# Performance work log

Hardware: AMD Instinct MI355X
Metric: run time of the kernel (lower is better)

The kernel has to match this reference:

```python
import jax, jax.numpy as jnp
from jax import lax
import numpy as np

D_MODEL = 1024
BATCH = 8
SEQ = 8192
DEPTH = 2
DEC_BATCH = 16
DEC_SEQ = 4096

GRID_W = 64
N_BRANCH = 3

NA_HEADS = 8
NA_HEAD_DIM = 64
NA_WIDTH = NA_HEADS * NA_HEAD_DIM
NA_WIN_ROWS = 8
NA_WIN_COLS = 16
NA_COL_BLOCK = 16
NA_KEY_COLS = 2 * NA_COL_BLOCK
NA_RPB_ROWS = 2 * NA_WIN_ROWS - 1
NA_RPB_COLS = 2 * NA_WIN_COLS - 1

MLA_HEADS = 8
MLA_NOPE = 64
MLA_ROPE = 32
MLA_QK = MLA_NOPE + MLA_ROPE
MLA_V = 64
MLA_WIDTH = MLA_HEADS * MLA_V
MLA_Q_RANK = 256
MLA_KV_RANK = 128
MLA_Q_BLOCK = 128
ROPE_THETA = 10000.0

RW_HEADS = 8
RW_HEAD_DIM = 64
RW_WIDTH = RW_HEADS * RW_HEAD_DIM
RW_DECAY_RANK = 64
RW_A_RANK = 64
RW_G_RANK = 128
RW_LN_EPS = 64e-5
RW_IN = 3 * RW_WIDTH + 2 * RW_DECAY_RANK + 2 * RW_A_RANK + RW_G_RANK
RW_SPLITS = (RW_WIDTH, 2 * RW_WIDTH, 3 * RW_WIDTH, 3 * RW_WIDTH + 2 * RW_DECAY_RANK, 3 * RW_WIDTH + 2 * RW_DECAY_RANK + 2 * RW_A_RANK)

D_FF = ((8 * D_MODEL // 3 + 255) // 256) * 256

IN_SIZES = (NA_WIDTH, NA_WIDTH, NA_WIDTH, MLA_Q_RANK, MLA_KV_RANK, MLA_ROPE, RW_IN, N_BRANCH * D_MODEL)
D_IN = sum(IN_SIZES)
IN_SPLITS = tuple(int(s) for s in np.cumsum(IN_SIZES)[:-1])
NORM_EPS = 1e-6


def rms_norm(x, g):
    xf = x.astype(jnp.float32)
    y = xf * lax.rsqrt(jnp.mean(xf * xf, axis=-1, keepdims=True) + NORM_EPS)
    return (y * g.astype(jnp.float32)).astype(x.dtype)


def axial_rope(seq_len):
    t = jnp.arange(seq_len, dtype=jnp.int32)
    row = (t // GRID_W).astype(jnp.float32)
    col = (t % GRID_W).astype(jnp.float32)
    n_freq = MLA_ROPE // 4
    inv_freq = ROPE_THETA ** (-jnp.arange(n_freq, dtype=jnp.float32) / n_freq)
    ang = jnp.concatenate([row[:, None] * inv_freq, col[:, None] * inv_freq], axis=-1)
    return jnp.cos(ang), jnp.sin(ang)


def apply_rope(x, cos, sin):
    half = x.shape[-1] // 2
    xf = x.astype(jnp.float32)
    x1, x2 = xf[..., :half], xf[..., half:]
    c = cos[None, :, None, :]
    s = sin[None, :, None, :]
    return jnp.concatenate([x1 * c - x2 * s, x1 * s + x2 * c], axis=-1).astype(x.dtype)


def neighbourhood_attention(q, k, v, rpb):
    b, L, h, dh = q.shape
    rows = L // GRID_W
    wr = min(NA_WIN_ROWS, rows)
    ncb = GRID_W // NA_COL_BLOCK
    qg = q.reshape(b, rows, ncb, NA_COL_BLOCK, h, dh)
    kg = k.reshape(b, rows, GRID_W, h, dh)
    vg = v.reshape(b, rows, GRID_W, h, dh)
    j = np.arange(ncb)
    kc_start = np.clip(j * NA_COL_BLOCK - NA_WIN_COLS // 2, 0, GRID_W - NA_KEY_COLS)
    key_cols = kc_start[:, None] + np.arange(NA_KEY_COLS)[None, :]
    q_cols = j[:, None] * NA_COL_BLOCK + np.arange(NA_COL_BLOCK)[None, :]
    win_start = np.clip(q_cols - NA_WIN_COLS // 2, 0, GRID_W - NA_WIN_COLS)
    kc = key_cols[:, None, :]
    col_ok = (kc >= win_start[:, :, None]) & (kc < win_start[:, :, None] + NA_WIN_COLS)
    dc_idx = np.clip(kc - q_cols[:, :, None] + NA_WIN_COLS - 1, 0, NA_RPB_COLS - 1)
    col_bias = rpb.astype(jnp.float32)[:, :, dc_idx]
    col_mask = jnp.asarray(col_ok)[None, None, :, :, None, :]
    scale = dh ** -0.5

    def one_row(r):
        rs = jnp.clip(r - wr // 2, 0, rows - wr)
        k_rows = lax.dynamic_slice_in_dim(kg, rs, wr, axis=1)
        v_rows = lax.dynamic_slice_in_dim(vg, rs, wr, axis=1)
        k_blk = k_rows[:, :, key_cols]
        v_blk = v_rows[:, :, key_cols]
        q_row = lax.dynamic_index_in_dim(qg, r, axis=1, keepdims=False)
        s = jnp.einsum('bjqhd,bwjkhd->bhjqwk', q_row, k_blk, preferred_element_type=jnp.float32) * scale
        dr_idx = rs + jnp.arange(wr) - r + NA_WIN_ROWS - 1
        bias = jnp.transpose(jnp.take(col_bias, dr_idx, axis=1), (0, 2, 3, 1, 4))
        s = jnp.where(col_mask, s + bias[None], -jnp.inf)
        p = jax.nn.softmax(s.reshape(b, h, ncb, NA_COL_BLOCK, wr * NA_KEY_COLS), axis=-1)
        p = p.reshape(s.shape).astype(v.dtype)
        o = jnp.einsum('bhjqwk,bwjkhd->bjqhd', p, v_blk)
        return o.reshape(b, GRID_W, h * dh)

    out = lax.map(one_row, jnp.arange(rows))
    return jnp.transpose(out, (1, 0, 2, 3)).reshape(b, L, h * dh)


def mla_attention(cq, ckv, kr, cq_norm, ckv_norm, w_uq, w_ukv, q_norm, k_norm, cos, sin):
    b, L, _ = cq.shape
    q = (rms_norm(cq, cq_norm) @ w_uq).reshape(b, L, MLA_HEADS, MLA_QK)
    kv = (rms_norm(ckv, ckv_norm) @ w_ukv).reshape(b, L, MLA_HEADS, MLA_NOPE + MLA_V)
    k_nope, v = kv[..., :MLA_NOPE], kv[..., MLA_NOPE:]
    k = jnp.concatenate([k_nope, jnp.broadcast_to(kr[:, :, None, :], (b, L, MLA_HEADS, MLA_ROPE))], axis=-1)
    q = rms_norm(q, q_norm)
    k = rms_norm(k, k_norm)
    q = jnp.concatenate([q[..., :MLA_NOPE], apply_rope(q[..., MLA_NOPE:], cos, sin)], axis=-1)
    k = jnp.concatenate([k[..., :MLA_NOPE], apply_rope(k[..., MLA_NOPE:], cos, sin)], axis=-1)
    nblk = L // MLA_Q_BLOCK
    qb = jnp.transpose(q.reshape(b, nblk, MLA_Q_BLOCK, MLA_HEADS, MLA_QK), (1, 0, 2, 3, 4))
    scale = MLA_QK ** -0.5

    def one_block(qi):
        s = jnp.einsum('bqhd,bkhd->bhqk', qi, k, preferred_element_type=jnp.float32) * scale
        p = jax.nn.softmax(s, axis=-1).astype(v.dtype)
        return jnp.einsum('bhqk,bkhd->bqhd', p, v)

    o = lax.map(one_block, qb)
    return jnp.transpose(o, (1, 0, 2, 3, 4)).reshape(b, L, MLA_WIDTH)


def centred_shift(p):
    prev = jnp.pad(p[:, :-1], ((0, 0), (1, 0), (0, 0)))
    nxt = jnp.pad(p[:, 1:], ((0, 0), (0, 1), (0, 0)))
    return 0.5 * (prev + nxt)


def to_heads(t):
    return t.reshape(t.shape[:-1] + (RW_HEADS, RW_HEAD_DIM))


def rwkv7_scan(r, w, k, v, kk, a, reverse):
    b, L, h, n = r.shape

    def step(S, inp):
        r_t, w_t, k_t, v_t, kk_t, a_t = inp
        s_kk = jnp.einsum('bhvk,bhk->bhv', S, kk_t)
        S = S * w_t[:, :, None, :] - s_kk[..., None] * (kk_t * a_t)[:, :, None, :] + v_t[..., None] * k_t[:, :, None, :]
        return S, jnp.einsum('bhvk,bhk->bhv', S, r_t)

    xs = tuple(jnp.moveaxis(t, 1, 0) for t in (r, w, k, v, kk, a))
    s0 = jnp.zeros((b, h, n, n), jnp.float32)
    _, ys = lax.scan(step, s0, xs, reverse=reverse)
    return jnp.moveaxis(ys, 0, 1)


def rwkv7_mix(p, mu, w0, w_up, a0, a_up, g_up, k_k, k_a, r_k, ln_w, ln_b):
    f32 = jnp.float32
    b, L, _ = p.shape
    p = p.astype(f32)
    p = p + mu.astype(f32) * (centred_shift(p) - p)
    r, k, v, wd, ad, gd = jnp.split(p, RW_SPLITS, axis=-1)
    wd = jnp.tanh(wd).reshape(b, L, 2, RW_DECAY_RANK)
    ad = ad.reshape(b, L, 2, RW_A_RANK)
    w_raw = w0.astype(f32) + jnp.einsum('bldr,drc->bldc', wd, w_up.astype(f32))
    decay = jnp.exp(-jnp.exp(-jax.nn.softplus(-w_raw) - 0.5))
    a = jax.nn.sigmoid(a0.astype(f32) + jnp.einsum('bldr,drc->bldc', ad, a_up.astype(f32)))
    g = jax.nn.sigmoid(gd) @ g_up.astype(f32)
    kk = to_heads(k * k_k.astype(f32))
    kk = kk * lax.rsqrt(jnp.sum(kk * kk, axis=-1, keepdims=True) + 1e-12)
    kd = k[:, :, None, :] * (1.0 + (a - 1.0) * k_a.astype(f32))
    rh, vh = to_heads(r), to_heads(v)
    y = (rwkv7_scan(rh, to_heads(decay[:, :, 0]), to_heads(kd[:, :, 0]), vh, kk, to_heads(a[:, :, 0]), False)
         + rwkv7_scan(rh, to_heads(decay[:, :, 1]), to_heads(kd[:, :, 1]), vh, kk, to_heads(a[:, :, 1]), True))
    mean = jnp.mean(y, axis=-1, keepdims=True)
    var = jnp.mean(jnp.square(y - mean), axis=-1, keepdims=True)
    y = ((y - mean) * lax.rsqrt(var + RW_LN_EPS)).reshape(b, L, RW_WIDTH) * ln_w.astype(f32) + ln_b.astype(f32)
    bonus = jnp.sum(rh[:, :, None] * to_heads(kd) * r_k.astype(f32), axis=(2, -1))
    y = y + (bonus[..., None] * vh).reshape(b, L, RW_WIDTH)
    return y * g


def encoder_trunk(x, norm1_g, w_in, b_gate, na_q_norm, na_k_norm, na_rpb, na_proj,
                  mla_cq_norm, mla_ckv_norm, mla_w_uq, mla_w_ukv, mla_q_norm, mla_k_norm, mla_proj,
                  rw_mu, rw_w0, rw_w_up, rw_a0, rw_a_up, rw_g_up, rw_k_k, rw_k_a, rw_r_k, rw_ln_w, rw_ln_b, rw_proj,
                  w_out, norm2_g, ffn_w_gate, ffn_w_up, ffn_w_down):
    b, L, d = x.shape
    cos, sin = axial_rope(L)
    for l in range(DEPTH):
        h = rms_norm(x, norm1_g[l])
        proj = h @ w_in[l]
        qa, ka, va, cq, ckv, kr, rw_cols, gate_in = jnp.split(proj, IN_SPLITS, axis=-1)
        qa = rms_norm(qa.reshape(b, L, NA_HEADS, NA_HEAD_DIM), na_q_norm[l])
        ka = rms_norm(ka.reshape(b, L, NA_HEADS, NA_HEAD_DIM), na_k_norm[l])
        va = va.reshape(b, L, NA_HEADS, NA_HEAD_DIM)
        y_a = neighbourhood_attention(qa, ka, va, na_rpb[l]) @ na_proj[l]
        y_b = mla_attention(cq, ckv, kr, mla_cq_norm[l], mla_ckv_norm[l], mla_w_uq[l], mla_w_ukv[l],
                            mla_q_norm[l], mla_k_norm[l], cos, sin) @ mla_proj[l]
        y_c = rwkv7_mix(rw_cols, rw_mu[l], rw_w0[l], rw_w_up[l], rw_a0[l], rw_a_up[l], rw_g_up[l],
                        rw_k_k[l], rw_k_a[l], rw_r_k[l], rw_ln_w[l], rw_ln_b[l]).astype(x.dtype) @ rw_proj[l]
        gates = jax.nn.sigmoid((gate_in + b_gate[l]).astype(jnp.float32)).astype(x.dtype).reshape(b, L, N_BRANCH, d)
        mixed = gates[:, :, 0] * y_a + gates[:, :, 1] * y_b + gates[:, :, 2] * y_c
        x = x + mixed @ w_out[l]
        h2 = rms_norm(x, norm2_g[l])
        x = x + (jax.nn.silu(h2 @ ffn_w_gate[l]) * (h2 @ ffn_w_up[l])) @ ffn_w_down[l]
    return x


def setup_inputs(seed: int = 0) -> dict:
    key = jax.random.key(seed)
    ks = iter(jax.random.split(key, 48))

    def nrm(shape, scale):
        return scale * jax.random.normal(next(ks), shape, dtype=jnp.float32)

    def gain(shape):
# ... rest of the reference not shown
```

## Files before the change

kernel.hip:

```cpp
#include <hip/hip_runtime.h>
#include <hip/hip_cooperative_groups.h>
#include <cstdio>
#include <cstdint>
namespace cg = cooperative_groups;
namespace pg8 {
#define PG8_LAS __attribute__((address_space(3)))
typedef unsigned short bf16_t;
typedef short bf16x8 __attribute__((ext_vector_type(8)));
typedef float f32x4 __attribute__((ext_vector_type(4)));
typedef unsigned u32x4 __attribute__((ext_vector_type(4)));
constexpr int BM = 256, BK = 64, HALF = 128, HTB = HALF * BK * 2  , STAGE_BYTES = 8 * HTB, NXCD = 8, WGM = 8;

__host__ __device__ __forceinline__ int lds_byte(int r, int c) { const int st = (r >> 4) * 2 + (c >> 5), rr = r & 15, cc = c & 31, ob = rr * 64 + cc * 2; return st * 1024 + (ob ^ (((ob >> 9) & 1) << 5)); }
__host__ __device__ __forceinline__ void stage_rc(int b, int& R, int& C) { const int st = b / 1024, sb = b % 1024, swz = sb ^ (((sb >> 9) & 1) << 5); R = (st >> 1) * 16 + swz / 64; C = (st & 1) * 32 + (swz % 64) / 2; }
__host__ __device__ __forceinline__ int perm32(int rho) { const int n = rho >> 4, i = rho & 15; return 8 * (i >> 2) + 4 * n + (i & 3); }

struct Unit { int pm, pn; };
struct Gemm { const bf16_t* A; const bf16_t* Bt; int M, N, K; };

struct StaticOrder {
    int nM, nN, nwg, G, c;
    __host__ __device__ void init(int M, int N, int G_, int c_) { nM = M / BM; nN = N / BM; nwg = nM * nN; G = G_; c = c_; }
    __host__ __device__ bool next(int i, Unit& u) const {
        const long L = (long)i * G + c; if (L >= nwg) return false;
// ... 301 lines not shown
        v4u o; o.x = pk2(s[0 * 33], s[1 * 33]); o.y = pk2(s[2 * 33], s[3 * 33]); o.z = pk2(s[4 * 33], s[5 * 33]); o.w = pk2(s[6 * 33], s[7 * 33]);
        const int nn = n0 + n; const int drow = mode ? ((nn >> 7) * 256 + row_off + (nn & 127)) : (row_off + nn);
        *(v4u*)(WT + (size_t)drow * ldt + koff + k0 + 8 * c) = o; }
    asm volatile("s_waitcnt lgkmcnt(0)" ::: "memory");
}
__device__ __forceinline__ void transpose_job(const float* W, int ldw, int K, int N, bf16* WT, int ldt, int koff, int row_off, int mode, LAS float* scr, int gw, int ngw, int lane) {
    const int nitems = (K / 64) * (N / 32);
    for (int it = gw; it < nitems; it += ngw) transpose_item(W, ldw, N, WT, ldt, koff, row_off, mode, scr, it, lane);
}
__device__ __forceinline__ void zero_bytes(unsigned char* p, size_t nbytes, size_t gtid, size_t ngt) {
    const v4u z = {0u, 0u, 0u, 0u};
    for (size_t i = gtid; i < nbytes / 16; i += ngt) ((v4u*)p)[i] = z;
}

__device__ __forceinline__ void phase_norm(const float* x, const float* g, bf16* hb, int Tg, int gw, int ngw, int lane) {
    for (int t = gw; t < Tg; t += ngw) {
        const f32x4* xr = (const f32x4*)(x + (size_t)t * DM) + lane; f32x4 v[4]; float s = 0.f;
#pragma unroll
        for (int j = 0; j < 4; ++j) { v[j] = xr[64 * j]; s += (v[j].x * v[j].x + v[j].y * v[j].y) + (v[j].z * v[j].z + v[j].w * v[j].w); }
        const float inv = rsqrtf(wave_sum(s) * (1.f / DM) + NEPS);
        v2u* o8 = (v2u*)(hb + (size_t)t * DM) + lane;
#pragma unroll
        for (int j = 0; j < 4; ++j) { const f32x4 gg = ((const f32x4*)g)[lane + 64 * j]; v2u o; o.x = pk2(v[j].x * inv * gg.x, v[j].y * inv * gg.y); o.y = pk2(v[j].z * inv * gg.z, v[j].w * inv * gg.w); o8[64 * j] = o; }
    }
}

__device__ __forceinline__ void phase_post_proj(CP pp, int l, bf16* proj, bf16* mla_a, bf16* rw_a, _Float16* rs, _Float16* ktmp, size_t asz, int Tg, int L, int gw, int ngw, int lane) {
    const float* gq = pp->in[5] + l * 64; const float* gk = pp->in[6] + l * 64;
    const float* gcq = pp->in[9] + l * 256; const float* gckv = pp->in[10] + l * 128;
    const float* mu = pp->in[16] + l * 1920; const float* kkw = pp->in[22] + l * 512;
    for (int t = gw; t < Tg; t += ngw) {
        bf16* row = proj + (size_t)t * DPROJ; const int tpos = t % L;
        {
            const int gi = 8 * (lane & 7);
            v4u qv = *(const v4u*)(row + 8 * lane); float f[8]; UNPACK8(qv, f); float ss = 0.f;
#pragma unroll
            for (int i = 0; i < 8; ++i) ss += f[i] * f[i];
            float inv = rsqrtf(sum8(ss) * (1.f / 64.f) + NEPS) * NA_QS;
#pragma unroll
            for (int i = 0; i < 8; ++i) f[i] = f[i] * inv * gq[gi + i];
            PACK8(qv, f); *(v4u*)(row + 8 * lane) = qv;
            v4u kv = *(const v4u*)(row + C_KA + 8 * lane); UNPACK8(kv, f); ss = 0.f;
#pragma unroll
            for (int i = 0; i < 8; ++i) ss += f[i] * f[i];
            inv = rsqrtf(sum8(ss) * (1.f / 64.f) + NEPS);
#pragma unroll
            for (int i = 0; i < 8; ++i) f[i] = f[i] * inv * gk[gi + i];
            PACK8(kv, f); *(v4u*)(row + C_KA + 8 * lane) = kv;
        }
        {
            const v2u cv = *(const v2u*)(row + C_CQ + 4 * lane); float a0 = bflo(cv.x), a1 = bfhi(cv.x), a2 = bflo(cv.y), a3 = bfhi(cv.y);
            float inv = rsqrtf(wave_sum(a0 * a0 + a1 * a1 + a2 * a2 + a3 * a3) * (1.f / 256.f) + NEPS);
            const f32x4 gg = *(const f32x4*)(gcq + 4 * lane); v2u o; o.x = pk2(a0 * inv * gg.x, a1 * inv * gg.y); o.y = pk2(a2 * inv * gg.z, a3 * inv * gg.w);
            *(v2u*)(mla_a + (size_t)t * 384 + 4 * lane) = o;
            const unsigned kvv = *(const unsigned*)(row + C_CKV + 2 * lane); a0 = bflo(kvv); a1 = bfhi(kvv);
            inv = rsqrtf(wave_sum(a0 * a0 + a1 * a1) * (1.f / 128.f) + NEPS);
            *(unsigned*)(mla_a + (size_t)t * 384 + 256 + 2 * lane) = pk2(a0 * inv * gckv[2 * lane], a1 * inv * gckv[2 * lane + 1]);
        }
        const bool hasp = tpos > 0, hasn = tpos < L - 1;
#pragma unroll
        for (int it = 0; it < 4; ++it) {
            const int c0 = (it * 64 + lane) * 8;
            if (it < 3 || lane < 48) {
                const bf16* src = row + C_RW + c0; float pc[8], pp[8], pn[8];
                { const v4u v = *(const v4u*)src; UNPACK8(v, pc); }
                if (hasp) { const v4u v = *(const v4u*)(src - DPROJ); UNPACK8(v, pp); } else {
#pragma unroll
                    for (int i = 0; i < 8; ++i) pp[i] = 0.f; }
                if (hasn) { const v4u v = *(const v4u*)(src + DPROJ); UNPACK8(v, pn); } else {
#pragma unroll
                    for (int i = 0; i < 8; ++i) pn[i] = 0.f; }
#pragma unroll
                for (int i = 0; i < 8; ++i) pc[i] = pc[i] + mu[c0 + i] * (0.5f * (pp[i] + pn[i]) - pc[i]);
                if (it == 0) { h8 o;
#pragma unroll
                    for (int i = 0; i < 8; ++i) o[i] = (_Float16)pc[i];
                    *(h8*)(rs + (size_t)t * 512 + c0) = o; }
                else if (it == 1) { const int c = c0 - 512; h8 o; float kk[8]; float ss = 0.f;
#pragma unroll
                    for (int i = 0; i < 8; ++i) { o[i] = (_Float16)pc[i]; kk[i] = pc[i] * kkw[c + i]; ss += kk[i] * kk[i]; }
                    *(h8*)(ktmp + (size_t)t * 512 + c) = o;
                    const float inv = rsqrtf(sum8(ss) + 1e-12f);
#pragma unroll
                    for (int i = 0; i < 8; ++i) o[i] = (_Float16)(kk[i] * inv);
                    *(h8*)(rs + 2 * asz + (size_t)t * 512 + c) = o; }
                else if (it == 2) { const int c = c0 - 1024; h8 o;
// ... 7 lines not shown
            }
        }
    }
}

__device__ __forceinline__ void phase_mla_post(CP pp, int l, bf16* mraw, const bf16* proj, bf16* mk, int Tg, int L, int gw, int ngw, int lane) {
    const float* gq = pp->in[13] + l * 96; const float* gk = pp->in[14] + l * 96;
    const float gqn = gq[lane], gkn = gk[lane], gqr = lane < 32 ? gq[64 + lane] : 0.f, gkr = lane < 32 ? gk[64 + lane] : 0.f;
    const int fi = lane & 7; const float invf = __expf(-(float)fi * (9.210340371976184f / 8.f));
    for (int t = gw; t < Tg; t += ngw) {
        const int tpos = t % L; const float pos = (float)(((lane & 15) < 8) ? (tpos >> 6) : (tpos & 63));
        float rev = pos * invf * 0.15915494309189535f; rev -= floorf(rev);
        const float cs = __builtin_amdgcn_cosf(rev), sn = __builtin_amdgcn_sinf(rev);
        bf16* mrow = mraw + (size_t)t * 1792; bf16* krow = mk + (size_t)t * 768;
        const float krv = lane < 32 ? bf2f(proj[(size_t)t * DPROJ + C_KR + lane]) : 0.f;
#pragma unroll 2
        for (int h = 0; h < 8; ++h) {
            {   float qn = bf2f(mrow[h * 96 + lane]); float qr = lane < 32 ? bf2f(mrow[h * 96 + 64 + lane]) : 0.f;
                const float inv = rsqrtf(wave_sum(qn * qn + qr * qr) * (1.f / 96.f) + NEPS);
                qn = qn * inv * gqn; qr = qr * inv * gqr;
                const float pr = __shfl_xor(qr, 16);
                const float ro = (lane < 16) ? (qr * cs - pr * sn) : (pr * sn + qr * cs);
                mrow[h * 96 + lane] = f2bf(qn * MLA_QS); if (lane < 32) mrow[h * 96 + 64 + lane] = f2bf(ro * MLA_QS); }
            {   float kn = bf2f(mrow[768 + h * 128 + lane]); float kr = krv;
                const float inv = rsqrtf(wave_sum(kn * kn + kr * kr) * (1.f / 96.f) + NEPS);
                kn = kn * inv * gkn; kr = kr * inv * gkr;
                const float pr = __shfl_xor(kr, 16);
                const float ro = (lane < 16) ? (kr * cs - pr * sn) : (pr * sn + kr * cs);
                krow[h * 96 + lane] = f2bf(kn); if (lane < 32) krow[h * 96 + 64 + lane] = f2bf(ro); }
        }
    }
}

__device__ __forceinline__ void phase_rw_post(CP pp, int l, const _Float16* rs, size_t asz, const bf16* yfb, bf16* yc, int Tg, int gw, int ngw, int lane) {
    const float* lnw = pp->in[25] + l * 512 + 8 * lane; const float* lnb = pp->in[26] + l * 512 + 8 * lane; const float* rk = pp->in[24] + l * 512 + 8 * lane;
    for (int t = gw; t < Tg; t += ngw) {
        const size_t o = (size_t)t * 512 + 8 * lane; float y[8], f[8];
        { const v4u a = *(const v4u*)(yfb + o); const v4u b = *(const v4u*)(yfb + asz + o); UNPACK8(a, y); UNPACK8(b, f); }
        float s = 0.f;
// ... 76 lines not shown
            t = d1.zw * vv2; t = a1.zw * ns2 + t; S[3] = S[3] * w1.zw + t;
            f2 qd = S[0] * r0.xy; qd = S[1] * r0.zw + qd; qd = S[2] * r1.xy + qd; qd = S[3] * r1.zw + qd;
            yv[jj] = red8(qd.x + qd.y);
        }
            if (ko == 0) {
#pragma unroll
                for (int jj = 0; jj < 4; ++jj) pyc[ystep * (j0 + jj)] = f2bf(yv[jj]); }
        }
        if (c + 1 < NC) SCAN_PUT(SBUF - cur);
        __syncthreads();
    }
#undef SCAN_PUT
}

constexpr int MKP = 208, MVP = 144, MBUF = 64 * MKP + 64 * MVP;
__device__ __forceinline__ void mla_unit(int u, int L, const bf16* mraw, const bf16* mk, bf16* yb, LAS unsigned char* lds) {
    const int tid = ltid(), lane = tid & 63, w = tid >> 6, q32 = lane & 31, hi = lane >> 5;
    const int nqb = L >> 8, qb = u % nqb, sh = u / nqb, h = sh & 7, s = sh >> 3;
    const size_t base = (size_t)s * L; const int NT = L >> 6;
    const size_t qtok = base + qb * 256 + w * 32 + q32;
    bf16x8 qf[6];
#pragma unroll
    for (int ks = 0; ks < 6; ++ks) qf[ks] = *(const bf16x8*)(mraw + qtok * 1792 + h * 96 + ks * 16 + hi * 8);
    const int kkey0 = tid / 12, kch0 = tid % 12, kkey1 = (tid + 512) / 12, kch1 = (tid + 512) % 12; const bool k2 = tid < 256;
    const bf16* ks0 = mk + (base + kkey0) * 768 + h * 96 + kch0 * 8; const bf16* ks1 = mk + (base + kkey1) * 768 + h * 96 + kch1 * 8;
    const int vkey = tid >> 3, vch = tid & 7;
    const bf16* vs = mraw + (base + vkey) * 1792 + 768 + h * 128 + 64 + vch * 8;
    const int kd0 = kkey0 * MKP + kch0 * 16, kd1 = kkey1 * MKP + kch1 * 16, vd = 64 * MKP + vkey * MVP + vch * 16;
    v4u rk0, rk1 = {0u, 0u, 0u, 0u}, rv;
    rk0 = *(const v4u*)ks0; if (k2) rk1 = *(const v4u*)ks1; rv = *(const v4u*)vs;
    *(LAS v4u*)(lds + kd0) = rk0; if (k2) *(LAS v4u*)(lds + kd1) = rk1; *(LAS v4u*)(lds + vd) = rv;
    __syncthreads();
    const int kmap = 16 * (q32 >> 4) + 8 * ((q32 >> 2) & 1) + (q32 & 3) + 4 * ((q32 >> 3) & 1);
    const int koff = kmap * MKP + hi * 16;
    const int voff = 64 * MKP + (8 * hi + ((lane & 15) >> 2)) * MVP + (16 * ((lane >> 4) & 1) + 4 * (lane & 3)) * 2;
    f32x16 o0 = {}, o1 = {}; float m = -1e30f, lsum = 0.f;
    for (int kt = 0; kt < NT; ++kt) {
        const int cur = (kt & 1) * MBUF, nxt = MBUF - cur;
        if (kt + 1 < NT) { const size_t adv = (size_t)(kt + 1) * 64; rk0 = *(const v4u*)(ks0 + adv * 768); if (k2) rk1 = *(const v4u*)(ks1 + adv * 768); rv = *(const v4u*)(vs + adv * 1792); }
        f32x16 s0 = {}, s1 = {};
#pragma unroll
        for (int ks = 0; ks < 6; ++ks) {
            const bf16x8 a0 = *(const LAS bf16x8*)(lds + cur + koff + ks * 32), a1 = *(const LAS bf16x8*)(lds + cur + koff + 32 * MKP + ks * 32);
            s0 = __builtin_amdgcn_mfma_f32_32x32x16_bf16(a0, qf[ks], s0, 0, 0, 0); s1 = __builtin_amdgcn_mfma_f32_32x32x16_bf16(a1, qf[ks], s1, 0, 0, 0);
        }
        float mt = fmaxf(s0[0], s1[0]);
#pragma unroll
        for (int r = 1; r < 16; ++r) mt = fmaxf(mt, fmaxf(s0[r], s1[r]));
        mt = fmaxf(mt, __shfl_xor(mt, 32));
        const float mn = fmaxf(m, mt), alpha = __builtin_amdgcn_exp2f(m - mn); m = mn;
        float ps = 0.f;
#pragma unroll
        for (int r = 0; r < 16; ++r) { s0[r] = __builtin_amdgcn_exp2f(s0[r] - mn); s1[r] = __builtin_amdgcn_exp2f(s1[r] - mn); ps += s0[r] + s1[r]; }
        lsum = lsum * alpha + ps;
#pragma unroll
        for (int r = 0; r < 16; ++r) { o0[r] *= alpha; o1[r] *= alpha; }
#pragma unroll
        for (int kb = 0; kb < 2; ++kb)
#pragma unroll
            for (int g = 0; g < 2; ++g) {
                v4u pw;
                if (kb == 0) { pw.x = pk2(s0[8 * g + 0], s0[8 * g + 1]); pw.y = pk2(s0[8 * g + 2], s0[8 * g + 3]); pw.z = pk2(s0[8 * g + 4], s0[8 * g + 5]); pw.w = pk2(s0[8 * g + 6], s0[8 * g + 7]); }
                else         { pw.x = pk2(s1[8 * g + 0], s1[8 * g + 1]); pw.y = pk2(s1[8 * g + 2], s1[8 * g + 3]); pw.z = pk2(s1[8 * g + 4], s1[8 * g + 5]); pw.w = pk2(s1[8 * g + 6], s1[8 * g + 7]); }
                const bf16x8 pf = __builtin_bit_cast(bf16x8, pw);
                const int vb = cur + voff + (kb * 32 + 16 * g) * MVP;
                const s16x4 a00 = __builtin_amdgcn_ds_read_tr16_b64_v4i16((LAS s16x4*)(lds + vb)), a01 = __builtin_amdgcn_ds_read_tr16_b64_v4i16((LAS s16x4*)(lds + vb + 4 * MVP));
                const s16x4 a10 = __builtin_amdgcn_ds_read_tr16_b64_v4i16((LAS s16x4*)(lds + vb + 64)), a11 = __builtin_amdgcn_ds_read_tr16_b64_v4i16((LAS s16x4*)(lds + vb + 64 + 4 * MVP));
                const bf16x8 v0 = {a00[0], a00[1], a00[2], a00[3], a01[0], a01[1], a01[2], a01[3]}, v1 = {a10[0], a10[1], a10[2], a10[3], a11[0], a11[1], a11[2], a11[3]};
                o0 = __builtin_amdgcn_mfma_f32_32x32x16_bf16(v0, pf, o0, 0, 0, 0); o1 = __builtin_amdgcn_mfma_f32_32x32x16_bf16(v1, pf, o1, 0, 0, 0);
            }
        if (kt + 1 < NT) { *(LAS v4u*)(lds + nxt + kd0) = rk0; if (k2) *(LAS v4u*)(lds + nxt + kd1) = rk1; *(LAS v4u*)(lds + nxt + vd) = rv; }
        __syncthreads();
    }
    lsum += __shfl_xor(lsum, 32);
    const float inv = 1.f / lsum;
    bf16* orow = yb + qtok * 512 + h * 64 + 4 * hi;
#pragma unroll
    for (int rq = 0; rq < 4; ++rq) {
        v2u a, b; a.x = pk2(o0[4 * rq] * inv, o0[4 * rq + 1] * inv); a.y = pk2(o0[4 * rq + 2] * inv, o0[4 * rq + 3] * inv);
        b.x = pk2(o1[4 * rq] * inv, o1[4 * rq + 1] * inv); b.y = pk2(o1[4 * rq + 2] * inv, o1[4 * rq + 3] * inv);
        *(v2u*)(orow + 8 * rq) = a; *(v2u*)(orow + 32 + 8 * rq) = b;
    }
}

constexpr int NVP = 144;
__device__ __forceinline__ void na_unit(int u, int L, int l, const float* rpb_all, const bf16* proj, bf16* ya, LAS unsigned char* lds) {
    const int tid = ltid(); const int lane = tid & 63, w = tid >> 6, i16 = lane & 15, quad = lane >> 4;
    const int rows = L >> 6; const int hq = u & 3, sr = u >> 2, r = sr % rows, s = sr / rows;
    const int h = 2 * hq + (w >> 2), j = w & 3;
    const int rs = min(max(r - 4, 0), rows - 8), kc0 = min(max(16 * j - 8, 0), 32);
    const size_t base = (size_t)s * L;
    const size_t qtok = base + r * 64 + 16 * j + i16;
    bf16x8 qf[2];
    qf[0] = *(const bf16x8*)(proj + qtok * DPROJ + h * 64 + quad * 8); qf[1] = *(const bf16x8*)(proj + qtok * DPROJ + h * 64 + 32 + quad * 8);
    const int cA = (i16 >> 2) * 8 + (i16 & 3);
    f32x4 sa[8], sb[8];
#pragma unroll
// ... 42 lines not shown
#pragma unroll
        for (int wl = 0; wl < 2; ++wl) { const int wr = 2 * ck + wl;
            v4u pw; pw.x = pk2(sa[wr][0], sa[wr][1]); pw.y = pk2(sa[wr][2], sa[wr][3]); pw.z = pk2(sb[wr][0], sb[wr][1]); pw.w = pk2(sb[wr][2], sb[wr][3]);
            const bf16x8 pf = __builtin_bit_cast(bf16x8, pw);
#pragma unroll
            for (int db = 0; db < 4; ++db) { const int vb = toff + wl * 32 * NVP + db * 32;
                const s16x4 t0 = __builtin_amdgcn_ds_read_tr16_b64_v4i16((LAS s16x4*)(vw + vb)), t1 = __builtin_amdgcn_ds_read_tr16_b64_v4i16((LAS s16x4*)(vw + vb + 4 * NVP));
                const bf16x8 vf = {t0[0], t0[1], t0[2], t0[3], t1[0], t1[1], t1[2], t1[3]};
                oc[db] = __builtin_amdgcn_mfma_f32_16x16x32_bf16(vf, pf, oc[db], 0, 0, 0); }
        }
    }
    const float inv = 1.f / ls;
    bf16* orow = ya + qtok * 512 + h * 64 + quad * 4;
#pragma unroll
    for (int db = 0; db < 4; ++db) { v2u o; o.x = pk2(oc[db][0] * inv, oc[db][1] * inv); o.y = pk2(oc[db][2] * inv, oc[db][3] * inv); *(v2u*)(orow + db * 16) = o; }
}

constexpr int NPH = 13;
__device__ __forceinline__ void run_phase(CP pp, int st, LAS unsigned char* lds) {
    volatile LAS unsigned* lctl = (volatile LAS unsigned*)(lds + LDS_RING);
    const int tid = ltid(), lane = tid & 63, wave = __builtin_amdgcn_readfirstlane(tid >> 6);
    int bid_ = blockIdx.x; asm volatile("" : "+s"(bid_));
    const int NB = gridDim.x, gw = bid_ * 8 + wave, ngw = NB * 8;
    const int ph = st % NPH, gl = st / NPH, l = gl & 1, g = gl >> 1;
    unsigned char* ws = pp->ws; const int Tg = pp->Tg;
    const Reg R{ws, (size_t)Tg};
    const size_t asz = (size_t)Tg * 512;
    const int t0 = g * Tg; const int L = (t0 < NPROMPT) ? 8192 : 4096;
    float* xout = pp->out + (size_t)t0 * DM;
    int gid0 = 0, gidn = 0;
// ... 85 lines not shown
#pragma unroll 1
            for (int d = 0; d < 2; ++d) {
                transpose_job(pp->in[18] + (size_t)(l * 2 + d) * 64 * 512, 512, 64, 512, (bf16*)(wb + WO_RU), 384, 64 * d, 512 * d, 0, scr, gw, ngw, lane);
                transpose_job(pp->in[20] + (size_t)(l * 2 + d) * 64 * 512, 512, 64, 512, (bf16*)(wb + WO_RU), 384, 128 + 64 * d, 1024 + 512 * d, 0, scr, gw, ngw, lane); }
            transpose_job(pp->in[21] + (size_t)l * 128 * 512, 512, 128, 512, (bf16*)(wb + WO_RU), 384, 256, 2048, 0, scr, gw, ngw, lane);
        }
    }
}

__global__ void __launch_bounds__(512, 2) mega(Params p) {
    extern __shared__ __attribute__((aligned(16))) unsigned char lds_raw[];
    LAS unsigned char* lds = (LAS unsigned char*)lds_raw;
    cg::grid_group grid = cg::this_grid();
    if (blockIdx.x == 0 && threadIdx.x == 0) { Params* d = (Params*)(p.ws + WS_PARAMS); *d = p; }
    const int nsteps = p.G * 2 * NPH;
    grid.sync();
#pragma unroll 1
    for (int st = -2; st < nsteps; ++st) {
        int s2 = st; asm volatile("" : "+s"(s2));
        CP pp = (CP)(p.ws + WS_PARAMS); asm volatile("" : "+s"(pp));
        if (s2 < 0) run_phase0(pp, s2 + 2, lds); else run_phase(pp, s2, lds);
        grid.sync();
    }
}

extern "C" void kernel_launch(void* const* d_in, const int* in_sizes, int n_in, void* d_out, int out_size, void* d_ws, size_t ws_size, hipStream_t stream) {
    static int grid = 0;
    if (grid == 0) {
        int dev = 0, cus = 0, per_cu = 0;
        hipGetDevice(&dev); hipDeviceGetAttribute(&cus, hipDeviceAttributeMultiprocessorCount, dev);
        hipFuncSetAttribute((const void*)mega, hipFuncAttributeMaxDynamicSharedMemorySize, LDS_BYTES);
        hipOccupancyMaxActiveBlocksPerMultiprocessor(&per_cu, (const void*)mega, 512, LDS_BYTES);
        (void)hipGetLastError();
        if (per_cu < 1) per_cu = 1;
        grid = cus * per_cu;
    }
    int G = 2;
// ... 10 lines not shown
```

Measured before the change: 26.94 ms.

## Replace grid sync with hierarchical XCD barrier and pipeline MLA softmax loop

Swaps cooperative grid.sync between phases for a custom two-level barrier: blocks first sync per XCD via counters, then one leader per XCD syncs globally. This cuts the cost of the many phase barriers. The MLA attention loop is rebuilt as a triple-buffered, software-pipelined loop. It overlaps QK MFMAs of the next tile with exp and PV of the previous one, and uses a lazy max rescale that only fires when scores exceed a threshold. Smaller edits batch loads in the norm, post-projection and MLA q/k norm phases for more memory-level parallelism. Risks: the barrier relies on spin timeouts and XCC-id counting, and the lazy-rescale threshold could cause overflow.

```diff
diff --git a/kernel.hip b/kernel.hip
--- a/kernel.hip
+++ b/kernel.hip
@@ -339,14 +339,19 @@
 }
 
 __device__ __forceinline__ void phase_norm(const float* x, const float* g, bf16* hb, int Tg, int gw, int ngw, int lane) {
-    for (int t = gw; t < Tg; t += ngw) {
-        const f32x4* xr = (const f32x4*)(x + (size_t)t * DM) + lane; f32x4 v[4]; float s = 0.f;
-#pragma unroll
-        for (int j = 0; j < 4; ++j) { v[j] = xr[64 * j]; s += (v[j].x * v[j].x + v[j].y * v[j].y) + (v[j].z * v[j].z + v[j].w * v[j].w); }
-        const float inv = rsqrtf(wave_sum(s) * (1.f / DM) + NEPS);
-        v2u* o8 = (v2u*)(hb + (size_t)t * DM) + lane;
-#pragma unroll
-        for (int j = 0; j < 4; ++j) { const f32x4 gg = ((const f32x4*)g)[lane + 64 * j]; v2u o; o.x = pk2(v[j].x * inv * gg.x, v[j].y * inv * gg.y); o.y = pk2(v[j].z * inv * gg.z, v[j].w * inv * gg.w); o8[64 * j] = o; }
+    for (int t = gw; t < Tg; t += 2 * ngw) {
+        const int t2 = (t + ngw < Tg) ? t + ngw : t;
+        const f32x4* xa = (const f32x4*)(x + (size_t)t * DM) + lane; const f32x4* xb = (const f32x4*)(x + (size_t)t2 * DM) + lane; f32x4 va[4], vb[4]; float sa = 0.f, sb = 0.f;
+#pragma unroll
+        for (int j = 0; j < 4; ++j) { va[j] = xa[64 * j]; vb[j] = xb[64 * j]; }
+#pragma unroll
+        for (int j = 0; j < 4; ++j) { sa += (va[j].x * va[j].x + va[j].y * va[j].y) + (va[j].z * va[j].z + va[j].w * va[j].w); sb += (vb[j].x * vb[j].x + vb[j].y * vb[j].y) + (vb[j].z * vb[j].z + vb[j].w * vb[j].w); }
+        const float ia = rsqrtf(wave_sum(sa) * (1.f / DM) + NEPS), ib = rsqrtf(wave_sum(sb) * (1.f / DM) + NEPS);
+        v2u* oa = (v2u*)(hb + (size_t)t * DM) + lane; v2u* ob = (v2u*)(hb + (size_t)t2 * DM) + lane;
+#pragma unroll
+        for (int j = 0; j < 4; ++j) { const f32x4 gg = ((const f32x4*)g)[lane + 64 * j]; v2u o;
+            o.x = pk2(va[j].x * ia * gg.x, va[j].y * ia * gg.y); o.y = pk2(va[j].z * ia * gg.z, va[j].w * ia * gg.w); oa[64 * j] = o;
+            o.x = pk2(vb[j].x * ib * gg.x, vb[j].y * ib * gg.y); o.y = pk2(vb[j].z * ib * gg.z, vb[j].w * ib * gg.w); ob[64 * j] = o; }
     }
 }
 
@@ -356,16 +361,22 @@
     const float* mu = pp->in[16] + l * 1920; const float* kkw = pp->in[22] + l * 512;
     for (int t = gw; t < Tg; t += ngw) {
         bf16* row = proj + (size_t)t * DPROJ; const int tpos = t % L;
+        const bool hasp = tpos > 0, hasn = tpos < L - 1;
+        v4u qv = *(const v4u*)(row + 8 * lane), kv = *(const v4u*)(row + C_KA + 8 * lane); const v2u cv = *(const v2u*)(row + C_CQ + 4 * lane); const unsigned kvv = *(const unsigned*)(row + C_CKV + 2 * lane);
+        v4u rwc[4], rwp[4], rwn[4];
+#pragma unroll
+        for (int it = 0; it < 4; ++it) { const int c0 = (it * 64 + lane) * 8; const v4u z = {0u, 0u, 0u, 0u}; rwc[it] = z; rwp[it] = z; rwn[it] = z;
+            if (it < 3 || lane < 48) { const bf16* src = row + C_RW + c0; rwc[it] = *(const v4u*)src; if (hasp) rwp[it] = *(const v4u*)(src - DPROJ); if (hasn) rwn[it] = *(const v4u*)(src + DPROJ); } }
         {
             const int gi = 8 * (lane & 7);
-            v4u qv = *(const v4u*)(row + 8 * lane); float f[8]; UNPACK8(qv, f); float ss = 0.f;
+            float f[8]; UNPACK8(qv, f); float ss = 0.f;
 #pragma unroll
             for (int i = 0; i < 8; ++i) ss += f[i] * f[i];
             float inv = rsqrtf(sum8(ss) * (1.f / 64.f) + NEPS) * NA_QS;
 #pragma unroll
             for (int i = 0; i < 8; ++i) f[i] = f[i] * inv * gq[gi + i];
             PACK8(qv, f); *(v4u*)(row + 8 * lane) = qv;
-            v4u kv = *(const v4u*)(row + C_KA + 8 * lane); UNPACK8(kv, f); ss = 0.f;
+            UNPACK8(kv, f); ss = 0.f;
 #pragma unroll
             for (int i = 0; i < 8; ++i) ss += f[i] * f[i];
             inv = rsqrtf(sum8(ss) * (1.f / 64.f) + NEPS);
@@ -374,27 +385,19 @@
             PACK8(kv, f); *(v4u*)(row + C_KA + 8 * lane) = kv;
         }
         {
-            const v2u cv = *(const v2u*)(row + C_CQ + 4 * lane); float a0 = bflo(cv.x), a1 = bfhi(cv.x), a2 = bflo(cv.y), a3 = bfhi(cv.y);
+            float a0 = bflo(cv.x), a1 = bfhi(cv.x), a2 = bflo(cv.y), a3 = bfhi(cv.y);
             float inv = rsqrtf(wave_sum(a0 * a0 + a1 * a1 + a2 * a2 + a3 * a3) * (1.f / 256.f) + NEPS);
             const f32x4 gg = *(const f32x4*)(gcq + 4 * lane); v2u o; o.x = pk2(a0 * inv * gg.x, a1 * inv * gg.y); o.y = pk2(a2 * inv * gg.z, a3 * inv * gg.w);
             *(v2u*)(mla_a + (size_t)t * 384 + 4 * lane) = o;
-            const unsigned kvv = *(const unsigned*)(row + C_CKV + 2 * lane); a0 = bflo(kvv); a1 = bfhi(kvv);
+            a0 = bflo(kvv); a1 = bfhi(kvv);
             inv = rsqrtf(wave_sum(a0 * a0 + a1 * a1) * (1.f / 128.f) + NEPS);
             *(unsigned*)(mla_a + (size_t)t * 384 + 256 + 2 * lane) = pk2(a0 * inv * gckv[2 * lane], a1 * inv * gckv[2 * lane + 1]);
         }
-        const bool hasp = tpos > 0, hasn = tpos < L - 1;
 #pragma unroll
         for (int it = 0; it < 4; ++it) {
             const int c0 = (it * 64 + lane) * 8;
             if (it < 3 || lane < 48) {
-                const bf16* src = row + C_RW + c0; float pc[8], pp[8], pn[8];
-                { const v4u v = *(const v4u*)src; UNPACK8(v, pc); }
-                if (hasp) { const v4u v = *(const v4u*)(src - DPROJ); UNPACK8(v, pp); } else {
-#pragma unroll
-                    for (int i = 0; i < 8; ++i) pp[i] = 0.f; }
-                if (hasn) { const v4u v = *(const v4u*)(src + DPROJ); UNPACK8(v, pn); } else {
-#pragma unroll
-                    for (int i = 0; i < 8; ++i) pn[i] = 0.f; }
+                float pc[8], pp[8], pn[8]; UNPACK8(rwc[it], pc); UNPACK8(rwp[it], pp); UNPACK8(rwn[it], pn);
 #pragma unroll
                 for (int i = 0; i < 8; ++i) pc[i] = pc[i] + mu[c0 + i] * (0.5f * (pp[i] + pn[i]) - pc[i]);
                 if (it == 0) { h8 o;
@@ -432,15 +435,18 @@
         const float cs = __builtin_amdgcn_cosf(rev), sn = __builtin_amdgcn_sinf(rev);
         bf16* mrow = mraw + (size_t)t * 1792; bf16* krow = mk + (size_t)t * 768;
         const float krv = lane < 32 ? bf2f(proj[(size_t)t * DPROJ + C_KR + lane]) : 0.f;
-#pragma unroll 2
+        bf16 lqn[8], lqr[8], lkn[8];
+#pragma unroll
+        for (int h = 0; h < 8; ++h) { lqn[h] = mrow[h * 96 + lane]; lqr[h] = mrow[h * 96 + 64 + (lane & 31)]; lkn[h] = mrow[768 + h * 128 + lane]; }
+#pragma unroll
         for (int h = 0; h < 8; ++h) {
-            {   float qn = bf2f(mrow[h * 96 + lane]); float qr = lane < 32 ? bf2f(mrow[h * 96 + 64 + lane]) : 0.f;
+            {   float qn = bf2f(lqn[h]); float qr = lane < 32 ? bf2f(lqr[h]) : 0.f;
                 const float inv = rsqrtf(wave_sum(qn * qn + qr * qr) * (1.f / 96.f) + NEPS);
                 qn = qn * inv * gqn; qr = qr * inv * gqr;
                 const float pr = __shfl_xor(qr, 16);
                 const float ro = (lane < 16) ? (qr * cs - pr * sn) : (pr * sn + qr * cs);
                 mrow[h * 96 + lane] = f2bf(qn * MLA_QS); if (lane < 32) mrow[h * 96 + 64 + lane] = f2bf(ro * MLA_QS); }
-            {   float kn = bf2f(mrow[768 + h * 128 + lane]); float kr = krv;
+            {   float kn = bf2f(lkn[h]); float kr = krv;
                 const float inv = rsqrtf(wave_sum(kn * kn + kr * kr) * (1.f / 96.f) + NEPS);
                 kn = kn * inv * gkn; kr = kr * inv * gkr;
                 const float pr = __shfl_xor(kr, 16);
@@ -547,6 +553,8 @@
 }
 
 constexpr int MKP = 208, MVP = 144, MBUF = 64 * MKP + 64 * MVP;
+#define MLA_THR 6.0f
+__device__ __forceinline__ float max3f(float a, float b, float c) { return fmaxf(fmaxf(a, b), c); }
 __device__ __forceinline__ void mla_unit(int u, int L, const bf16* mraw, const bf16* mk, bf16* yb, LAS unsigned char* lds) {
     const int tid = ltid(), lane = tid & 63, w = tid >> 6, q32 = lane & 31, hi = lane >> 5;
     const int nqb = L >> 8, qb = u % nqb, sh = u / nqb, h = sh & 7, s = sh >> 3;
@@ -561,50 +569,60 @@
     const bf16* vs = mraw + (base + vkey) * 1792 + 768 + h * 128 + 64 + vch * 8;
     const int kd0 = kkey0 * MKP + kch0 * 16, kd1 = kkey1 * MKP + kch1 * 16, vd = 64 * MKP + vkey * MVP + vch * 16;
     v4u rk0, rk1 = {0u, 0u, 0u, 0u}, rv;
-    rk0 = *(const v4u*)ks0; if (k2) rk1 = *(const v4u*)ks1; rv = *(const v4u*)vs;
-    *(LAS v4u*)(lds + kd0) = rk0; if (k2) *(LAS v4u*)(lds + kd1) = rk1; *(LAS v4u*)(lds + vd) = rv;
+#define MLA_LOAD(t) do { const size_t adv_ = (size_t)(t) * 64; rk0 = *(const v4u*)(ks0 + adv_ * 768); if (k2) rk1 = *(const v4u*)(ks1 + adv_ * 768); rv = *(const v4u*)(vs + adv_ * 1792); } while (0)
+#define MLA_PUT(bo) do { *(LAS v4u*)(lds + (bo) + kd0) = rk0; if (k2) *(LAS v4u*)(lds + (bo) + kd1) = rk1; *(LAS v4u*)(lds + (bo) + vd) = rv; } while (0)
+    MLA_LOAD(0); MLA_PUT(0); MLA_LOAD(1); MLA_PUT(MBUF);
     __syncthreads();
     const int kmap = 16 * (q32 >> 4) + 8 * ((q32 >> 2) & 1) + (q32 & 3) + 4 * ((q32 >> 3) & 1);
     const int koff = kmap * MKP + hi * 16;
     const int voff = 64 * MKP + (8 * hi + ((lane & 15) >> 2)) * MVP + (16 * ((lane >> 4) & 1) + 4 * (lane & 3)) * 2;
-    f32x16 o0 = {}, o1 = {}; float m = -1e30f, lsum = 0.f;
-    for (int kt = 0; kt < NT; ++kt) {
-        const int cur = (kt & 1) * MBUF, nxt = MBUF - cur;
-        if (kt + 1 < NT) { const size_t adv = (size_t)(kt + 1) * 64; rk0 = *(const v4u*)(ks0 + adv * 768); if (k2) rk1 = *(const v4u*)(ks1 + adv * 768); rv = *(const v4u*)(vs + adv * 1792); }
-        f32x16 s0 = {}, s1 = {};
-#pragma unroll
-        for (int ks = 0; ks < 6; ++ks) {
-            const bf16x8 a0 = *(const LAS bf16x8*)(lds + cur + koff + ks * 32), a1 = *(const LAS bf16x8*)(lds + cur + koff + 32 * MKP + ks * 32);
-            s0 = __builtin_amdgcn_mfma_f32_32x32x16_bf16(a0, qf[ks], s0, 0, 0, 0); s1 = __builtin_amdgcn_mfma_f32_32x32x16_bf16(a1, qf[ks], s1, 0, 0, 0);
-        }
-        float mt = fmaxf(s0[0], s1[0]);
-#pragma unroll
-        for (int r = 1; r < 16; ++r) mt = fmaxf(mt, fmaxf(s0[r], s1[r]));
-        mt = fmaxf(mt, __shfl_xor(mt, 32));
-        const float mn = fmaxf(m, mt), alpha = __builtin_amdgcn_exp2f(m - mn); m = mn;
-        float ps = 0.f;
-#pragma unroll
-        for (int r = 0; r < 16; ++r) { s0[r] = __builtin_amdgcn_exp2f(s0[r] - mn); s1[r] = __builtin_amdgcn_exp2f(s1[r] - mn); ps += s0[r] + s1[r]; }
-        lsum = lsum * alpha + ps;
-#pragma unroll
-        for (int r = 0; r < 16; ++r) { o0[r] *= alpha; o1[r] *= alpha; }
-#pragma unroll
-        for (int kb = 0; kb < 2; ++kb)
-#pragma unroll
-            for (int g = 0; g < 2; ++g) {
-                v4u pw;
-                if (kb == 0) { pw.x = pk2(s0[8 * g + 0], s0[8 * g + 1]); pw.y = pk2(s0[8 * g + 2], s0[8 * g + 3]); pw.z = pk2(s0[8 * g + 4], s0[8 * g + 5]); pw.w = pk2(s0[8 * g + 6], s0[8 * g + 7]); }
-                else         { pw.x = pk2(s1[8 * g + 0], s1[8 * g + 1]); pw.y = pk2(s1[8 * g + 2], s1[8 * g + 3]); pw.z = pk2(s1[8 * g + 4], s1[8 * g + 5]); pw.w = pk2(s1[8 * g + 6], s1[8 * g + 7]); }
-                const bf16x8 pf = __builtin_bit_cast(bf16x8, pw);
-                const int vb = cur + voff + (kb * 32 + 16 * g) * MVP;
-                const s16x4 a00 = __builtin_amdgcn_ds_read_tr16_b64_v4i16((LAS s16x4*)(lds + vb)), a01 = __builtin_amdgcn_ds_read_tr16_b64_v4i16((LAS s16x4*)(lds + vb + 4 * MVP));
-                const s16x4 a10 = __builtin_amdgcn_ds_read_tr16_b64_v4i16((LAS s16x4*)(lds + vb + 64)), a11 = __builtin_amdgcn_ds_read_tr16_b64_v4i16((LAS s16x4*)(lds + vb + 64 + 4 * MVP));
-                const bf16x8 v0 = {a00[0], a00[1], a00[2], a00[3], a01[0], a01[1], a01[2], a01[3]}, v1 = {a10[0], a10[1], a10[2], a10[3], a11[0], a11[1], a11[2], a11[3]};
-                o0 = __builtin_amdgcn_mfma_f32_32x32x16_bf16(v0, pf, o0, 0, 0, 0); o1 = __builtin_amdgcn_mfma_f32_32x32x16_bf16(v1, pf, o1, 0, 0, 0);
-            }
-        if (kt + 1 < NT) { *(LAS v4u*)(lds + nxt + kd0) = rk0; if (k2) *(LAS v4u*)(lds + nxt + kd1) = rk1; *(LAS v4u*)(lds + nxt + vd) = rv; }
-        __syncthreads();
-    }
+    f32x16 o0 = {}, o1 = {}, negm = {}, pA0, pA1, pB0, pB1; float lsum = 0.f; v4u pw0, pw1, pw2, pw3;
+    int b_prev = 0, b_cur = MBUF, b_next = 2 * MBUF;
+#define MLA_KA(bo, ks) (*(const LAS bf16x8*)(lds + (bo) + koff + (ks) * 32))
+#define MLA_KB(bo, ks) (*(const LAS bf16x8*)(lds + (bo) + koff + 32 * MKP + (ks) * 32))
+#define MLA_QK2(C0, C1, bo, ks) do { C0 = __builtin_amdgcn_mfma_f32_32x32x16_bf16(MLA_KA(bo, ks), qf[ks], C0, 0, 0, 0); C1 = __builtin_amdgcn_mfma_f32_32x32x16_bf16(MLA_KB(bo, ks), qf[ks], C1, 0, 0, 0); } while (0)
+#define MLA_FIN8(P, g, PW) do { float e0 = __builtin_amdgcn_exp2f(P[8 * g + 0]), e1 = __builtin_amdgcn_exp2f(P[8 * g + 1]), e2 = __builtin_amdgcn_exp2f(P[8 * g + 2]), e3 = __builtin_amdgcn_exp2f(P[8 * g + 3]), \
+        e4 = __builtin_amdgcn_exp2f(P[8 * g + 4]), e5 = __builtin_amdgcn_exp2f(P[8 * g + 5]), e6 = __builtin_amdgcn_exp2f(P[8 * g + 6]), e7 = __builtin_amdgcn_exp2f(P[8 * g + 7]); \
+        lsum += ((e0 + e1) + (e2 + e3)) + ((e4 + e5) + (e6 + e7)); PW.x = pk2(e0, e1); PW.y = pk2(e2, e3); PW.z = pk2(e4, e5); PW.w = pk2(e6, e7); } while (0)
+#define MLA_VT(bo, kg, db) ({ const int vb_ = (bo) + voff + (kg) * 16 * MVP + (db) * 64; \
+        const s16x4 t0_ = __builtin_amdgcn_ds_read_tr16_b64_v4i16((LAS s16x4*)(lds + vb_)), t1_ = __builtin_amdgcn_ds_read_tr16_b64_v4i16((LAS s16x4*)(lds + vb_ + 4 * MVP)); \
+        (bf16x8){t0_[0], t0_[1], t0_[2], t0_[3], t1_[0], t1_[1], t1_[2], t1_[3]}; })
+#define MLA_PV(bo, kg, PW) do { const bf16x8 pf_ = __builtin_bit_cast(bf16x8, PW); o0 = __builtin_amdgcn_mfma_f32_32x32x16_bf16(MLA_VT(bo, kg, 0), pf_, o0, 0, 0, 0); o1 = __builtin_amdgcn_mfma_f32_32x32x16_bf16(MLA_VT(bo, kg, 1), pf_, o1, 0, 0, 0); } while (0)
+#define MLA_ROWMAX(C0, C1) ({ float a_ = max3f(C0[0], C0[1], C1[0]), b_ = max3f(C0[2], C0[3], C1[1]); a_ = max3f(a_, C1[2], C1[3]); \
+        _Pragma("unroll") for (int r_ = 4; r_ < 16; r_ += 4) { a_ = max3f(a_, C0[r_], C0[r_ + 1]); b_ = max3f(b_, C0[r_ + 2], C0[r_ + 3]); a_ = max3f(a_, C1[r_], C1[r_ + 1]); b_ = max3f(b_, C1[r_ + 2], C1[r_ + 3]); } \
+        const float m_ = fmaxf(a_, b_); fmaxf(m_, __shfl_xor(m_, 32)); })
+#define MLA_STEP(P0, P1, C0, C1, j, HASNEXT) do { \
+        if (HASNEXT) MLA_LOAD((j) + 1); \
+        C0 = negm; C1 = negm; \
+        MLA_QK2(C0, C1, b_cur, 0); MLA_QK2(C0, C1, b_cur, 1); MLA_FIN8(P0, 0, pw0); \
+        MLA_QK2(C0, C1, b_cur, 2); MLA_FIN8(P0, 1, pw1); \
+        MLA_QK2(C0, C1, b_cur, 3); MLA_FIN8(P1, 0, pw2); \
+        MLA_QK2(C0, C1, b_cur, 4); MLA_FIN8(P1, 1, pw3); \
+        MLA_QK2(C0, C1, b_cur, 5); \
+        MLA_PV(b_prev, 0, pw0); MLA_PV(b_prev, 1, pw1); \
+        const float mt_ = MLA_ROWMAX(C0, C1); \
+        MLA_PV(b_prev, 2, pw2); MLA_PV(b_prev, 3, pw3); \
+        if (__any(mt_ > MLA_THR)) { const float dl_ = fmaxf(mt_, 0.f); const float fs_ = __builtin_amdgcn_exp2f(-dl_); lsum *= fs_; \
+            _Pragma("unroll") for (int r_ = 0; r_ < 16; ++r_) { C0[r_] -= dl_; C1[r_] -= dl_; negm[r_] -= dl_; o0[r_] *= fs_; o1[r_] *= fs_; } } \
+        if (HASNEXT) MLA_PUT(b_next); \
+        __syncthreads(); \
+        { const int t_ = b_prev; b_prev = b_cur; b_cur = b_next; b_next = t_; } \
+    } while (0)
+    pA0 = negm; pA1 = negm;
+#pragma unroll
+    for (int ks = 0; ks < 6; ++ks) MLA_QK2(pA0, pA1, 0, ks);
+    { const float m0 = MLA_ROWMAX(pA0, pA1);
+#pragma unroll
+      for (int r = 0; r < 16; ++r) { pA0[r] -= m0; pA1[r] -= m0; negm[r] = -m0; } }
+    int jt = 1;
+#pragma unroll 1
+    for (; jt + 1 < NT; jt += 2) {
+        MLA_STEP(pA0, pA1, pB0, pB1, jt, true);
+        MLA_STEP(pB0, pB1, pA0, pA1, jt + 1, ((jt + 2) < NT));
+    }
+    if (jt < NT) { MLA_STEP(pA0, pA1, pB0, pB1, jt, false); pA0 = pB0; pA1 = pB1; }
+    MLA_FIN8(pA0, 0, pw0); MLA_FIN8(pA0, 1, pw1); MLA_FIN8(pA1, 0, pw2); MLA_FIN8(pA1, 1, pw3);
+    MLA_PV(b_prev, 0, pw0); MLA_PV(b_prev, 1, pw1); MLA_PV(b_prev, 2, pw2); MLA_PV(b_prev, 3, pw3);
     lsum += __shfl_xor(lsum, 32);
     const float inv = 1.f / lsum;
     bf16* orow = yb + qtok * 512 + h * 64 + 4 * hi;
@@ -614,6 +632,17 @@
         b.x = pk2(o1[4 * rq] * inv, o1[4 * rq + 1] * inv); b.y = pk2(o1[4 * rq + 2] * inv, o1[4 * rq + 3] * inv);
         *(v2u*)(orow + 8 * rq) = a; *(v2u*)(orow + 32 + 8 * rq) = b;
     }
+    __syncthreads();
+#undef MLA_LOAD
+#undef MLA_PUT
+#undef MLA_KA
+#undef MLA_KB
+#undef MLA_QK2
+#undef MLA_FIN8
+#undef MLA_VT
+#undef MLA_PV
+#undef MLA_ROWMAX
+#undef MLA_STEP
 }
 
 constexpr int NVP = 144;
@@ -686,6 +715,74 @@
     bf16* orow = ya + qtok * 512 + h * 64 + quad * 4;
 #pragma unroll
     for (int db = 0; db < 4; ++db) { v2u o; o.x = pk2(oc[db][0] * inv, oc[db][1] * inv); o.y = pk2(oc[db][2] * inv, oc[db][3] * inv); *(v2u*)(orow + db * 16) = o; }
+}
+
+#define XB_TMO      128
+#define XB_XCNT(j)  (256  + 64 * (j))
+#define XB_XSUB(j)  (1280 + 64 * (j))
+#define XB_XGEN(j)  (2304 + 64 * (j))
+#define XB_TOP      3328
+#define XB_TOPGEN   3392
+#define XCD_BAR_WORDS 3456
+#define XB_SPIN_CAP (1u << 18)
+
+__device__ __forceinline__ unsigned xb_ld(unsigned* p)              { return __hip_atomic_load(p, __ATOMIC_RELAXED, __HIP_MEMORY_SCOPE_AGENT); }
+__device__ __forceinline__ unsigned xb_add(unsigned* p, unsigned v) { return __hip_atomic_fetch_add(p, v, __ATOMIC_RELAXED, __HIP_MEMORY_SCOPE_AGENT); }
+__device__ __forceinline__ unsigned xb_xcc_id() { return (unsigned)__builtin_amdgcn_s_getreg((3 << 11) | 20) & 0xFu; }
+#define XB_SPIN(cond, bar) do { unsigned _sp = 0; while (cond) { __builtin_amdgcn_s_sleep(1); \
+    if ((++_sp & 255u) == 0u) { if (xb_ld(&(bar)[XB_TMO])) break; if (_sp > XB_SPIN_CAP) { atomicAdd(&(bar)[XB_TMO], 1u); break; } } } } while (0)
+
+struct XcdBarrier {
+    unsigned* bar; unsigned x;
+    volatile LAS unsigned* st;
+};
+
+__device__ __forceinline__ XcdBarrier xcd_barrier_post(unsigned* bar, volatile LAS unsigned* st) {
+    XcdBarrier b; b.bar = bar; b.x = xb_xcc_id(); b.st = st;
+    if (threadIdx.x == 0) (void)xb_add(&bar[XB_XCNT(b.x)], 1u);
+    return b;
+}
+__device__ __forceinline__ void xcd_barrier_complete(unsigned* bar, unsigned x, unsigned& nloc, unsigned& nx) {
+    const unsigned G = gridDim.x * gridDim.y * gridDim.z;
+    unsigned sum, cnt, mine, sp = 0u;
+    for (;;) {
+        sum = 0u; cnt = 0u; mine = 0u;
+#pragma unroll
+        for (unsigned j = 0; j < 16; ++j) { const unsigned c = xb_ld(&bar[XB_XCNT(j)]); sum += c; cnt += (c > 0u) ? 1u : 0u; mine = (j == x) ? c : mine; }
+        if (sum == G) break;
+        __builtin_amdgcn_s_sleep(1);
+        if ((++sp & 255u) == 0u) { if (xb_ld(&bar[XB_TMO])) break; if (sp > XB_SPIN_CAP) { atomicAdd(&bar[XB_TMO], 1u); break; } }
+    }
+    nloc = mine > 0u ? mine : 1u; nx = cnt > 0u ? cnt : 1u;
+}
+
+__device__ __forceinline__ void xcd_barrier(const XcdBarrier& b) {
+    asm volatile("s_waitcnt vmcnt(0)" ::: "memory");
+    __syncthreads();
+    if (threadIdx.x == 0) {
+        unsigned* bar = b.bar;
+        __builtin_amdgcn_s_waitcnt(0);
+        unsigned nloc = b.st[0], nx = b.st[1];
+        if (nloc == 0u) { xcd_barrier_complete(bar, b.x, nloc, nx); b.st[0] = nloc; b.st[1] = nx; }
+        const unsigned old = xb_add(&bar[XB_XSUB(b.x)], 1u);
+        const unsigned gen = old / nloc;
+        if (old + 1u == (gen + 1u) * nloc) {
+            __builtin_amdgcn_fence(__ATOMIC_RELEASE, "agent");
+            asm volatile("s_waitcnt vmcnt(0)" ::: "memory");
+            const unsigned og = xb_add(&bar[XB_TOP], 1u);
+            const unsigned tg = og / nx;
+            if (og + 1u == (tg + 1u) * nx) xb_add(&bar[XB_TOPGEN], 1u);
+            else XB_SPIN(xb_ld(&bar[XB_TOPGEN]) == tg, bar);
+            __builtin_amdgcn_fence(__ATOMIC_ACQUIRE, "agent");
+            xb_add(&bar[XB_XGEN(b.x)], 1u);
+            asm volatile("s_waitcnt vmcnt(0)" ::: "memory");
+        } else {
+            XB_SPIN(xb_ld(&bar[XB_XGEN(b.x)]) == gen, bar);
+            __builtin_amdgcn_fence(__ATOMIC_ACQUIRE, "agent");
+            asm volatile("s_waitcnt vmcnt(0)" ::: "memory");
+        }
+    }
+    __syncthreads();
 }
 
 constexpr int NPH = 13;
@@ -801,13 +898,17 @@
     cg::grid_group grid = cg::this_grid();
     if (blockIdx.x == 0 && threadIdx.x == 0) { Params* d = (Params*)(p.ws + WS_PARAMS); *d = p; }
     const int nsteps = p.G * 2 * NPH;
+    volatile LAS unsigned* bst = (volatile LAS unsigned*)(lds + LDS_RING + 32);
+    if (threadIdx.x == 0) { bst[0] = 0u; bst[1] = 0u; }
+    __syncthreads();
+    const XcdBarrier bar = xcd_barrier_post((unsigned*)(p.ws + WS_CTL) + 4096, bst);
     grid.sync();
 #pragma unroll 1
     for (int st = -2; st < nsteps; ++st) {
         int s2 = st; asm volatile("" : "+s"(s2));
         CP pp = (CP)(p.ws + WS_PARAMS); asm volatile("" : "+s"(pp));
         if (s2 < 0) run_phase0(pp, s2 + 2, lds); else run_phase(pp, s2, lds);
-        grid.sync();
+        xcd_barrier(bar);
     }
 }
 
```

Result: faster. 24.23 ms (-10.0%).
